# Kernel tuning notes

Hardware: AMD Instinct MI355X
Metric: run time of the kernel (lower is better)

## Reference

```python
"""One layer of a hybrid autoregressive decoder trunk with two parallel token mixers merged by learned per-channel sigmoid gates (Griffin/Hawk-style merge), modulated by a per-sequence conditioning vector (adaLN shift/scale/gate).

Inputs:  x (BATCH, SEQ, D_MODEL) float32 residual stream, c (BATCH, D_MODEL) float32 conditioning vector, plus per-layer parameters stacked on a leading DEPTH axis.
Output:  (BATCH, SEQ, D_MODEL) updated residual stream.

Layer math:
  shift, scale, gate = split(silu(c) @ W_ada + b_ada)
  h = RMSNorm(x) * (1 + scale) + shift
  [q | k | v | z_attn | u_conv | z_conv | g] = h @ W_in          (single combined input projection)
  branch A: causal dilated sliding-window attention, 3 head groups with (window, dilation)
            = (128,1), (512,4), (2048,16), QK-RMSNorm, NoPE; group outputs combined per head
            slot by their softmax denominators; times silu(z_attn); projected to D_MODEL.
  branch B: Conformer conv module: GLU -> causal depthwise conv (31) -> LayerNorm -> swish,
            times silu(z_conv); pointwise projection to D_MODEL.
  merged = sigmoid(g_A) * y_A + sigmoid(g_B) * y_B ;  x <- x + gate * (merged @ W_out)
"""
import jax, jax.numpy as jnp
from jax import lax
import numpy as np

D_MODEL = 1024
BATCH = 8
SEQ = 4096
DEPTH = 1

HEAD_DIM = 64
DILATED_GROUPS = ((128, 1), (512, 4), (2048, 16))
N_GROUPS = 3
HEADS_PER_GROUP = 8
ATTN_HEADS = N_GROUPS * HEADS_PER_GROUP
ATTN_QKV_WIDTH = ATTN_HEADS * HEAD_DIM
ATTN_WIDTH = HEADS_PER_GROUP * HEAD_DIM
CONV_WIDTH = D_MODEL // 2
CONV_KERNEL = 31
N_BRANCHES = 2
NORM_EPS = 1e-6
SPLITS = (ATTN_QKV_WIDTH, ATTN_QKV_WIDTH, ATTN_QKV_WIDTH, ATTN_WIDTH, 2 * CONV_WIDTH, CONV_WIDTH, N_BRANCHES * D_MODEL)
IN_WIDTH = 1536 * 3 + 512 + 1024 + 512 + 2048


def rms_norm(x, w):
    xf = x.astype(jnp.float32)
    y = xf * lax.rsqrt(jnp.mean(xf * xf, axis=-1, keepdims=True) + NORM_EPS)
    return (y * w.astype(jnp.float32)).astype(x.dtype)


def layer_norm(x, w, b):
    xf = x.astype(jnp.float32)
    mu = jnp.mean(xf, axis=-1, keepdims=True)
    var = jnp.mean(jnp.square(xf - mu), axis=-1, keepdims=True)
    y = (xf - mu) * lax.rsqrt(var + NORM_EPS)
    return (y * w.astype(jnp.float32) + b.astype(jnp.float32)).astype(x.dtype)


def dilated_window_attention(q, k, v, window, dilation):
    """Causal dilated sliding window: query t attends keys t, t-d, t-2d, ..., t-window.
    q, k, v: (B, S, H, Dh). Returns out (B, S, H, Dh) float32 and log-denominator lse (B, S, H).
    Keys are gathered by stride: positions with equal t mod d form a subsequence on which the
    pattern is a contiguous window of n = window // d past positions, evaluated with banded
    128-wide blocks (current block + previous block)."""
    B, S, H, Dh = q.shape
    d = dilation
    n = window // dilation
    L = S // d
    nb = -(-L // n)
    Lp = nb * n

    def to_sub(t):
        t = t.reshape(B, L, d, H, Dh).transpose(0, 2, 1, 3, 4).reshape(B * d, L, H, Dh)
        return jnp.pad(t, ((0, 0), (0, Lp - L), (0, 0), (0, 0)))

    qs, ks, vs = to_sub(q), to_sub(k), to_sub(v)
    BD = B * d
    qb = qs.reshape(BD, nb, n, H, Dh)

    def band(t):
        tp = jnp.pad(t, ((0, 0), (n, 0), (0, 0), (0, 0))).reshape(BD, nb + 1, n, H, Dh)
        return jnp.concatenate([tp[:, :-1], tp[:, 1:]], axis=2)

    kb, vb = band(ks), band(vs)
    s = jnp.einsum('bnqhd,bnkhd->bnhqk', qb, kb).astype(jnp.float32)
    blk = jnp.arange(nb)[:, None, None]
    qi = jnp.arange(n)[None, :, None]
    kj = jnp.arange(2 * n)[None, None, :]
    dist = qi + n - kj
    valid = (dist >= 0) & (dist <= n) & (blk * n - n + kj >= 0)
    s = jnp.where(valid[None, :, None], s, -jnp.inf)
    m = jnp.max(s, axis=-1, keepdims=True)
    p = jnp.exp(s - m)
    denom = jnp.sum(p, axis=-1, keepdims=True)
    o = jnp.einsum('bnhqk,bnkhd->bnqhd', p, vb.astype(jnp.float32))
    o = o / denom.transpose(0, 1, 3, 2, 4)
    lse = (m + jnp.log(denom))[..., 0].transpose(0, 1, 3, 2)

    def from_sub(t):
        rest = t.shape[3:]
        t = t.reshape((B, d, Lp) + rest)[:, :, :L]
        t = jnp.moveaxis(t, 1, 2)
        return t.reshape((B, S) + rest)

    return from_sub(o), from_sub(lse)


def depthwise_causal_conv(u, w, b):
    C = u.shape[-1]
    y = lax.conv_general_dilated(u, w.astype(u.dtype)[:, None, :], window_strides=(1,),
                                 padding=((CONV_KERNEL - 1, 0),),
                                 dimension_numbers=('NWC', 'WIO', 'NWC'),
                                 feature_group_count=C)
    return y + b.astype(u.dtype)


def hybrid_layer(x, c, w_ada, b_ada, norm_w, w_in, b_gate, q_norm_w, k_norm_w,
                 w_attn_proj, conv_w, conv_b, conv_ln_w, conv_ln_b, w_conv_proj, w_out):
    B, S, D = x.shape
    ada = jax.nn.silu(c) @ w_ada + b_ada
    shift, scale, gate = jnp.split(ada, 3, axis=-1)
    h = rms_norm(x, norm_w) * (1 + scale[:, None, :]) + shift[:, None, :]

    proj = h @ w_in
    offsets = tuple(int(o) for o in np.cumsum(SPLITS)[:-1])
    q, k, v, z_attn, u_conv, z_conv, g = jnp.split(proj, offsets, axis=-1)

    q = rms_norm(q.reshape(B, S, N_GROUPS, HEADS_PER_GROUP, HEAD_DIM), q_norm_w) * (HEAD_DIM ** -0.5)
    k = rms_norm(k.reshape(B, S, N_GROUPS, HEADS_PER_GROUP, HEAD_DIM), k_norm_w)
    v = v.reshape(B, S, N_GROUPS, HEADS_PER_GROUP, HEAD_DIM)
    outs, lses = [], []
    for gi, (window, dilation) in enumerate(DILATED_GROUPS):
        o, lse = dilated_window_attention(q[:, :, gi], k[:, :, gi], v[:, :, gi], window, dilation)
        outs.append(o)
        lses.append(lse)
    o_all = jnp.stack(outs, axis=0)
    wts = jax.nn.softmax(jnp.stack(lses, axis=0), axis=0)
    attn = jnp.sum(wts[..., None] * o_all, axis=0).reshape(B, S, ATTN_WIDTH).astype(x.dtype)
    y_attn = (attn * jax.nn.silu(z_attn)) @ w_attn_proj

    a_half, b_half = jnp.split(u_conv, 2, axis=-1)
    glu = a_half * jax.nn.sigmoid(b_half)
    cv = depthwise_causal_conv(glu, conv_w, conv_b)
    cv = jax.nn.silu(layer_norm(cv, conv_ln_w, conv_ln_b))
    y_conv = (cv * jax.nn.silu(z_conv)) @ w_conv_proj

    g_attn, g_conv = jnp.split(g + b_gate, 2, axis=-1)
    merged = jax.nn.sigmoid(g_attn) * y_attn + jax.nn.sigmoid(g_conv) * y_conv
    return x + gate[:, None, :] * (merged @ w_out)


def setup_inputs(seed: int = 0) -> dict:
    key = jax.random.key(seed)
    ks = jax.random.split(key, 18)
    f32 = jnp.float32

    def nrm(k, shape, scale):
        return jax.random.normal(k, shape, f32) * scale

    return {
        "x": nrm(ks[0], (BATCH, SEQ, D_MODEL), 1.0),
        "c": nrm(ks[1], (BATCH, D_MODEL), 1.0),
        "w_ada": nrm(ks[2], (DEPTH, D_MODEL, 3 * D_MODEL), D_MODEL ** -0.5),
        "b_ada": nrm(ks[3], (DEPTH, 3 * D_MODEL), 0.02),
        "norm_w": 1.0 + nrm(ks[4], (DEPTH, D_MODEL), 0.02),
        "w_in": nrm(ks[5], (DEPTH, D_MODEL, IN_WIDTH), D_MODEL ** -0.5),
        "b_gate": nrm(ks[6], (DEPTH, N_BRANCHES * D_MODEL), 0.02),
        "q_norm_w": 1.0 + nrm(ks[7], (DEPTH, HEAD_DIM), 0.02),
        "k_norm_w": 1.0 + nrm(ks[8], (DEPTH, HEAD_DIM), 0.02),
        "w_attn_proj": nrm(ks[9], (DEPTH, ATTN_WIDTH, D_MODEL), ATTN_WIDTH ** -0.5),
        "conv_w": nrm(ks[10], (DEPTH, CONV_KERNEL, CONV_WIDTH), CONV_KERNEL ** -0.5),
        "conv_b": nrm(ks[11], (DEPTH, CONV_WIDTH), 0.02),
        "conv_ln_w": 1.0 + nrm(ks[12], (DEPTH, CONV_WIDTH), 0.02),
        "conv_ln_b": nrm(ks[13], (DEPTH, CONV_WIDTH), 0.02),
        "w_conv_proj": nrm(ks[14], (DEPTH, CONV_WIDTH, D_MODEL), CONV_WIDTH ** -0.5),
        "w_out": nrm(ks[15], (DEPTH, D_MODEL, D_MODEL), D_MODEL ** -0.5),
    }


def reference(x, c, w_ada, b_ada, norm_w, w_in, b_gate, q_norm_w, k_norm_w,
              w_attn_proj, conv_w, conv_b, conv_ln_w, conv_ln_b, w_conv_proj, w_out):
    for l in range(DEPTH):
        x = hybrid_layer(x, c, w_ada[l], b_ada[l], norm_w[l], w_in[l], b_gate[l],
                         q_norm_w[l], k_norm_w[l], w_attn_proj[l], conv_w[l], conv_b[l],
                         conv_ln_w[l], conv_ln_b[l], w_conv_proj[l], w_out[l])
    return x
```

## Files before the change

### kernel.hip

```cpp
#include <hip/hip_runtime.h>
#include <cstdio>
#include <cstdint>

namespace pg8 {
#define PG8_LAS __attribute__((address_space(3)))
typedef unsigned short bf16_t;
typedef short bf16x8 __attribute__((ext_vector_type(8)));
typedef float f32x4 __attribute__((ext_vector_type(4)));
typedef unsigned u32x4 __attribute__((ext_vector_type(4)));
constexpr int BM = 256, BK = 64, HALF = 128, HTB = HALF * BK * 2, STAGE_BYTES = 8 * HTB, NXCD = 8, WGM = 8;

__host__ __device__ __forceinline__ int lds_byte(int r, int c) { const int st = (r >> 4) * 2 + (c >> 5), rr = r & 15, cc = c & 31, ob = rr * 64 + cc * 2; return st * 1024 + (ob ^ (((ob >> 9) & 1) << 5)); }
__host__ __device__ __forceinline__ void stage_rc(int b, int& R, int& C) { const int st = b / 1024, sb = b % 1024, swz = sb ^ (((sb >> 9) & 1) << 5); R = (st >> 1) * 16 + swz / 64; C = (st & 1) * 32 + (swz % 64) / 2; }
__host__ __device__ __forceinline__ int perm32(int rho) { const int n = rho >> 4, i = rho & 15; return 8 * (i >> 2) + 4 * n + (i & 3); }

struct Unit { int pm, pn; };
struct Gemm { const bf16_t* A; const bf16_t* Bt; int M, N, K; };

struct StaticOrder {
    int nM, nN, nwg, G, c;
    __host__ __device__ void init(int M, int N, int G_, int c_) { nM = M / BM; nN = N / BM; nwg = nM * nN; G = G_; c = c_; }
    __host__ __device__ bool next(int i, Unit& u) const {
        const long L = (long)i * G + c; if (L >= nwg) return false;
        int wgid = (int)L; { const int q = nwg / NXCD, r = nwg % NXCD, xcd = wgid % NXCD, off = wgid / NXCD; wgid = (xcd < r ? xcd * (q + 1) : r * (q + 1) + (xcd - r) * q) + off; }
        const int nig = WGM * nN, gid = wgid / nig, fm = gid * WGM, gsz = (nM - fm) < WGM ? (nM - fm) : WGM;
        u.pm = fm + ((wgid % nig) % gsz); u.pn = (wgid % nig) / gsz; return true;
    }
    __device__ __forceinline__ void a_ready(const Unit&) const {}
    __device__ __forceinline__ void done(const Unit&) const {}
};

typedef float f32x2_t __attribute__((ext_vector_type(2))); typedef __bf16 bf16x2_t __attribute__((ext_vector_type(2)));
__device__ __forceinline__ unsigned cvt_pk_bf16(float lo, float hi) { f32x2_t v = {lo, hi}; bf16x2_t b = __builtin_convertvector(v, bf16x2_t); return __builtin_bit_cast(unsigned, b); }
__device__ __forceinline__ float bf_lo(unsigned w) { return __uint_as_float(w << 16); }
__device__ __forceinline__ float bf_hi(unsigned w) { return __uint_as_float(w & 0xffff0000u); }
__device__ __forceinline__ float sigmoidf_(float x) { return __builtin_amdgcn_rcpf(1.0f + __builtin_amdgcn_exp2f(-1.4426950408889634f * x)); }
__device__ __forceinline__ u32x4 pack8(const f32x4& a, const f32x4& b) { u32x4 w; w.x = cvt_pk_bf16(a[0], a[1]); w.y = cvt_pk_bf16(a[2], a[3]); w.z = cvt_pk_bf16(b[0], b[1]); w.w = cvt_pk_bf16(b[2], b[3]); return w; }


constexpr float QSCALE = 0.125f * 1.4426950408889634f;
constexpr float NORM_EPS = 1e-6f;
struct EpiIn {
    static constexpr bool PERM = true, AFTER_DRAIN = false; static constexpr int MIDK = 0;
    bf16_t *Q; size_t qkv_stride; bf16_t *ZA; size_t zc_off; bf16_t *GLU, *SG; const float *qw, *kw, *bgate;
    __device__ __forceinline__ void operator()(const f32x4 (&acc)[2][2][4][2], const Unit& u, int wr, int wc, int fr, int fq) const {
        const int pn = u.pn; const int rowb = u.pm * BM + wr * 64 + fr;
        if (pn < 18) {
            const int kind = pn / 6, rel = pn - kind * 6, g = rel >> 1, hb = ((rel & 1) << 2) + wc, sh = 2 * g;
            bf16_t* base = Q + (size_t)kind * qkv_stride;
            f32x4 wv[2][2];
            if (kind < 2) { const float* w = qw; if (kind == 1) w = kw; const float sc = kind == 0 ? QSCALE : 1.0f;
#pragma unroll
                for (int bj = 0; bj < 2; ++bj)
#pragma unroll
                    for (int n = 0; n < 2; ++n) wv[bj][n] = *(const f32x4*)(w + 32 * bj + 8 * fq + 4 * n) * sc; }
#pragma unroll
            for (int ai = 0; ai < 2; ++ai)
#pragma unroll
                for (int m = 0; m < 4; ++m) {
                    const int row = rowb + ai * HALF + m * 16, b = row >> 12, t = row & 4095;
                    const int tp = ((t & ((1 << sh) - 1)) << (12 - sh)) | (t >> sh);
                    bf16_t* dst = base + ((size_t)(((b * 3 + g) * 8 + hb) * 4096 + tp) * 64 + 8 * fq);
                    f32x4 v00 = acc[ai][0][m][0], v01 = acc[ai][0][m][1], v10 = acc[ai][1][m][0], v11 = acc[ai][1][m][1];
                    if (kind < 2) {
                        f32x4 q = v00 * v00 + v01 * v01 + v10 * v10 + v11 * v11; float ss = (q[0] + q[1]) + (q[2] + q[3]);
                        ss += __shfl_xor(ss, 16); ss += __shfl_xor(ss, 32);
                        const float rstd = __builtin_amdgcn_rsqf(ss * (1.0f / 64.0f) + NORM_EPS);
                        v00 = v00 * rstd * wv[0][0]; v01 = v01 * rstd * wv[0][1]; v10 = v10 * rstd * wv[1][0]; v11 = v11 * rstd * wv[1][1];
                    }
                    __builtin_nontemporal_store(pack8(v00, v01), (u32x4*)(dst)); __builtin_nontemporal_store(pack8(v10, v11), (u32x4*)(dst + 32));
                }
        } else if (pn < 20 || (pn >= 24 && pn < 26)) {
            bf16_t* base = ZA + (pn < 20 ? (size_t)0 : zc_off); const int rel = pn < 20 ? pn - 18 : pn - 24; const int col0 = rel * BM + wc * 32 + 8 * fq;
#pragma unroll
            for (int ai = 0; ai < 2; ++ai)
#pragma unroll
                for (int m = 0; m < 4; ++m) { bf16_t* dst = base + (size_t)(rowb + ai * HALF + m * 16) * 512 + col0;
#pragma unroll
                    for (int bj = 0; bj < 2; ++bj) { f32x4 a = acc[ai][bj][m][0], b = acc[ai][bj][m][1];
#pragma unroll
                        for (int i = 0; i < 4; ++i) { a[i] = a[i] * sigmoidf_(a[i]); b[i] = b[i] * sigmoidf_(b[i]); }
                        __builtin_nontemporal_store(pack8(a, b), (u32x4*)(dst + bj * HALF)); } }
        } else if (pn < 24) {
            const int col0 = (pn - 20) * HALF + wc * 32 + 8 * fq;
#pragma unroll
            for (int ai = 0; ai < 2; ++ai)
#pragma unroll
                for (int m = 0; m < 4; ++m) { bf16_t* dst = GLU + (size_t)(rowb + ai * HALF + m * 16) * 512 + col0;
                    f32x4 a0 = acc[ai][0][m][0], a1 = acc[ai][0][m][1]; const f32x4 b0 = acc[ai][1][m][0], b1 = acc[ai][1][m][1];
#pragma unroll
                    for (int i = 0; i < 4; ++i) { a0[i] = a0[i] * sigmoidf_(b0[i]); a1[i] = a1[i] * sigmoidf_(b1[i]); }
                    __builtin_nontemporal_store(pack8(a0, a1), (u32x4*)(dst)); }
        } else {
            const int lc0 = (pn - 26) * BM + wc * 64 + 16 * fq;
            f32x4 bv[2][2];
#pragma unroll
            for (int bj = 0; bj < 2; ++bj)
#pragma unroll
                for (int n = 0; n < 2; ++n) bv[bj][n] = *(const f32x4*)(bgate + lc0 + 8 * bj + 4 * n);
#pragma unroll
            for (int ai = 0; ai < 2; ++ai)
#pragma unroll
                for (int m = 0; m < 4; ++m) { unsigned char* dst = (unsigned char*)SG + (size_t)(rowb + ai * HALF + m * 16) * 2048 + lc0;
                    u32x4 w;
#pragma unroll
                    for (int bj = 0; bj < 2; ++bj) { f32x4 a = acc[ai][bj][m][0] + bv[bj][0], b = acc[ai][bj][m][1] + bv[bj][1];
                        unsigned wa = 0u, wb = 0u;
#pragma unroll
                        for (int i = 0; i < 4; ++i) { wa = __builtin_amdgcn_cvt_pk_u8_f32(sigmoidf_(a[i]) * 255.0f, i, wa); wb = __builtin_amdgcn_cvt_pk_u8_f32(sigmoidf_(b[i]) * 255.0f, i, wb); }
                        if (bj == 0) { w.x = wa; w.y = wb; } else { w.z = wa; w.w = wb; } }
                    __builtin_nontemporal_store(w, (u32x4*)dst); }
        }
    }
};
struct EpiMerge2 {
    static constexpr bool PERM = true, AFTER_DRAIN = false; static constexpr int MIDK = 8;
    const unsigned char* SG; bf16_t* OUT;
    __device__ __forceinline__ void mid(f32x4 (&acc)[2][2][4][2], const Unit& u, int wr, int wc, int fr, int fq) const {
        asm volatile("" : "+v"(fr), "+v"(fq));
        const int rowb = u.pm * BM + wr * 64 + fr, col0 = u.pn * BM + wc * 32 + 8 * fq;
        typedef unsigned u32x2 __attribute__((ext_vector_type(2)));
#pragma unroll
        for (int ai = 0; ai < 2; ++ai)
#pragma unroll
            for (int m = 0; m < 4; ++m) { const size_t row = (size_t)(rowb + ai * HALF + m * 16);
#pragma unroll
                for (int bj = 0; bj < 2; ++bj) {
                    const u32x2 ga = *(const u32x2*)(SG + row * 2048 + col0 + bj * HALF), gc = *(const u32x2*)(SG + row * 2048 + 1024 + col0 + bj * HALF);
                    f32x4& a = acc[ai][bj][m][0]; f32x4& b = acc[ai][bj][m][1];
#pragma unroll
                    for (int i = 0; i < 4; ++i) {
                        a[i] *= (float)((ga.x >> (8 * i)) & 255u) * __builtin_amdgcn_rcpf(fmaxf((float)((gc.x >> (8 * i)) & 255u), 0.5f));
                        b[i] *= (float)((ga.y >> (8 * i)) & 255u) * __builtin_amdgcn_rcpf(fmaxf((float)((gc.y >> (8 * i)) & 255u), 0.5f)); } }
                if (m & 1) asm volatile("" ::: "memory"); }
    }
    __device__ __forceinline__ void operator()(const f32x4 (&acc)[2][2][4][2], const Unit& u, int wr, int wc, int fr, int fq) const {
        asm volatile("" : "+v"(fr), "+v"(fq));
        const int rowb = u.pm * BM + wr * 64 + fr, col0 = u.pn * BM + wc * 32 + 8 * fq;
        typedef unsigned u32x2 __attribute__((ext_vector_type(2)));
#pragma unroll
        for (int ai = 0; ai < 2; ++ai) {
            u32x2 gw[4][2];
#pragma unroll
            for (int m = 0; m < 4; ++m)
#pragma unroll
                for (int bj = 0; bj < 2; ++bj) gw[m][bj] = *(const u32x2*)(SG + (size_t)(rowb + ai * HALF + m * 16) * 2048 + 1024 + col0 + bj * HALF);
#pragma unroll
            for (int m = 0; m < 4; ++m) { const size_t row = (size_t)(rowb + ai * HALF + m * 16);
#pragma unroll
                for (int bj = 0; bj < 2; ++bj) { const u32x2 g2 = gw[m][bj];
                    f32x4 a = acc[ai][bj][m][0], b = acc[ai][bj][m][1];
#pragma unroll
                    for (int i = 0; i < 4; ++i) { a[i] *= fmaxf((float)((g2.x >> (8 * i)) & 255u), 0.5f) * (1.0f / 255.0f); b[i] *= fmaxf((float)((g2.y >> (8 * i)) & 255u), 0.5f) * (1.0f / 255.0f); }
                    *(u32x4*)(OUT + row * 1024 + col0 + bj * HALF) = pack8(a, b); } }
        }
    }
};
struct EpiOut {
    static constexpr bool PERM = true, AFTER_DRAIN = false; static constexpr int MIDK = 0;
    const float* X; float* OUT; const float* ADA; PG8_LAS unsigned char* scr;
    __device__ __forceinline__ void operator()(const f32x4 (&acc)[2][2][4][2], const Unit& u, int wr, int wc, int fr, int fq) const {
        asm volatile("" : "+v"(fr), "+v"(fq));
        const int r8 = 2 * fq + (fr >> 3), c8 = fr & 7;
        const int rowb = u.pm * BM + wr * 64 + r8, col0 = u.pn * BM + wc * 32 + 4 * c8; const int b = (u.pm * BM) >> 12;
        PG8_LAS unsigned char* w0 = scr + fr * 128 + 16 * ((2 * fq) ^ (fr & 7)); PG8_LAS unsigned char* w1 = scr + fr * 128 + 16 * ((2 * fq + 1) ^ (fr & 7));
        const PG8_LAS unsigned char* r0 = scr + r8 * 128 + 16 * (c8 ^ (r8 & 7)); const PG8_LAS unsigned char* r1 = r0 + 8 * 128;
        f32x4 gv[2];
#pragma unroll
        for (int bj = 0; bj < 2; ++bj) gv[bj] = *(const f32x4*)(ADA + (size_t)b * 3072 + 2048 + col0 + bj * HALF);
#pragma unroll
        for (int ai = 0; ai < 2; ++ai) {
            f32x4 xv[4][2][2];
#pragma unroll
            for (int m = 0; m < 4; ++m) { const size_t off = (size_t)(rowb + ai * HALF + m * 16) * 1024 + col0;
#pragma unroll
                for (int bj = 0; bj < 2; ++bj)
#pragma unroll
                    for (int h = 0; h < 2; ++h) xv[m][bj][h] = *(const f32x4*)(X + off + (size_t)h * 8 * 1024 + bj * HALF); }
#pragma unroll
            for (int m = 0; m < 4; ++m) { const size_t off = (size_t)(rowb + ai * HALF + m * 16) * 1024 + col0;
#pragma unroll
                for (int bj = 0; bj < 2; ++bj) {
                    *(PG8_LAS f32x4*)w0 = acc[ai][bj][m][0]; *(PG8_LAS f32x4*)w1 = acc[ai][bj][m][1];
                    const f32x4 t0 = *(const PG8_LAS f32x4*)r0, t1 = *(const PG8_LAS f32x4*)r1;
                    *(f32x4*)(OUT + off + bj * HALF) = xv[m][bj][0] + gv[bj] * t0;
                    *(f32x4*)(OUT + off + (size_t)8 * 1024 + bj * HALF) = xv[m][bj][1] + gv[bj] * t1; } }
        }
    }
};

template <class Epi, class Sched, bool ALIGN_EPI = false, bool SP2 = false>
__device__ __forceinline__ void gemm_phase(PG8_LAS unsigned char* lds, const Gemm g, const Sched& S, const Epi& E) {
    const int tid = threadIdx.x, wid = __builtin_amdgcn_readfirstlane(tid >> 6), lane = tid & 63, wr = wid >> 2, wc = wid & 3, fr = lane & 15, fq = lane >> 4;
    const int K = g.K, nt = K / BK;
    unsigned voffA[2], voffB[2];
#pragma unroll
    for (int i = 0; i < 2; ++i) { int R, C; stage_rc(tid * 16 + i * 8192, R, C); const int Rb = Epi::PERM ? ((R & ~31) + perm32(R & 31)) : R;
        voffA[i] = (unsigned)(R * K + C) * 2u; voffB[i] = (unsigned)(Rb * K + C) * 2u; }
    const size_t kstep = (size_t)(BK * 2);
    const size_t hstep = (size_t)HALF * K * 2;
    const size_t tstep = 2 * hstep;
    const unsigned ldsw = (unsigned)wid * 1024u;
    const int aoff = lds_byte(wr * 64 + fr, fq * 8), boff = lds_byte(wc * 32 + fr, fq * 8);
#define PG8_SA(b, h) (((b) * 2 + (h)) * HTB)
#define PG8_SB(b, h) ((4 + (b) * 2 + (h)) * HTB)
#define PG8_STAGE(bufoff, gbase, voff) do { _Pragma("unroll") for (int _i = 0; _i < 2; ++_i) \
        __builtin_amdgcn_global_load_lds((const unsigned*)((const char*)(gbase) + (voff)[_i]), (PG8_LAS unsigned*)(lds + (bufoff) + ldsw + _i * 8192), 16, 0, 0); } while (0)
// ... 163 lines not shown
    unsigned sum, cnt, mine, sp = 0u;
    for (;;) {
        sum = 0u; cnt = 0u; mine = 0u;
#pragma unroll
        for (unsigned j = 0; j < 16; ++j) { const unsigned c = xb_ld(&bar[XB_XCNT(j)]); sum += c; cnt += (c > 0u) ? 1u : 0u; mine = (j == x) ? c : mine; }
        if (sum == G) break;
        __builtin_amdgcn_s_sleep(1);
        if ((++sp & 255u) == 0u) { if (xb_ld(&bar[XB_TMO])) break; if (sp > XB_SPIN_CAP) { atomicAdd(&bar[XB_TMO], 1u); break; } }
    }
    nloc = mine > 0u ? mine : 1u; nx = cnt > 0u ? cnt : 1u;
}
__device__ __forceinline__ void xcd_barrier(const XcdBarrier& b) {
    asm volatile("s_waitcnt vmcnt(0)" ::: "memory");
    __syncthreads();
    if (threadIdx.x == 0) {
        unsigned* bar = b.bar;
        __builtin_amdgcn_s_waitcnt(0);
        unsigned nloc = b.st[0], nx = b.st[1];
        if (nloc == 0u) { xcd_barrier_complete(bar, b.x, nloc, nx); b.st[0] = nloc; b.st[1] = nx; }
        const unsigned old = xb_add(&bar[XB_XSUB(b.x)], 1u);
        const unsigned gen = old / nloc;
        if (old + 1u == (gen + 1u) * nloc) {
            __builtin_amdgcn_fence(__ATOMIC_RELEASE, "agent");
            asm volatile("s_waitcnt vmcnt(0)" ::: "memory");
            const unsigned og = xb_add(&bar[XB_TOP], 1u);
            const unsigned tg = og / nx;
            if (og + 1u == (tg + 1u) * nx) xb_add(&bar[XB_TOPGEN], 1u);
            else XB_SPIN(xb_ld(&bar[XB_TOPGEN]) == tg, bar);
            __builtin_amdgcn_fence(__ATOMIC_ACQUIRE, "agent");
            xb_add(&bar[XB_XGEN(b.x)], 1u);
            asm volatile("s_waitcnt vmcnt(0)" ::: "memory");
        } else {
            XB_SPIN(xb_ld(&bar[XB_XGEN(b.x)]) == gen, bar);
            __builtin_amdgcn_fence(__ATOMIC_ACQUIRE, "agent");
            asm volatile("s_waitcnt vmcnt(0)" ::: "memory");
        }
    }
    __syncthreads();
}

__device__ __forceinline__ float wave_sum(float v) {
#pragma unroll
    for (int o = 1; o < 64; o <<= 1) v += __shfl_xor(v, o);
    return v;
}
__device__ __forceinline__ unsigned f2bf(float f) { unsigned u = __builtin_bit_cast(unsigned, f); return (u + 0x7fffu + ((u >> 16) & 1u)) >> 16; }
__device__ __forceinline__ unsigned pk2(float lo, float hi) { return f2bf(lo) | (f2bf(hi) << 16); }

__device__ __forceinline__ int win_phys(int n0) {
    if (n0 < 4608) { const int reg = n0 / 1536, c = n0 - reg * 1536, head = c >> 6, dh = (c >> 5) & 1; return (reg * 6 + (head >> 2)) * 256 + 128 * dh + 32 * (head & 3); }
    if (n0 >= 5120 && n0 < 6144) { const int c = n0 - 5120, half = c >> 9, cc = c & 511; return (20 + (cc >> 7)) * 256 + 128 * half + (cc & 127); }
    return n0;
}
__device__ __forceinline__ int win_phys_g(int n) { const int c = n - 6656, cl = c & 255; return 6656 + (c & ~255) + 128 * ((cl >> 3) & 1) + 32 * (cl >> 6) + 8 * ((cl >> 4) & 3) + (cl & 7); }
template <bool WIN>
__device__ __forceinline__ void p0_transpose_item(const float* W, int K, int N, bf16* WT, LAS float* scr, int item, int lane, int ldt = 0) {
    if (ldt == 0) ldt = K;
    const int nblk = N / 32, kb = item / nblk, nb = item % nblk, k0 = 64 * kb, n0 = 32 * nb;
    const int prow = WIN ? win_phys(n0) : n0;
#pragma unroll 8
    for (int i = 0; i < 32; ++i) { const int kk = 2 * i + (lane >> 5); scr[kk * 33 + (lane & 31)] = __builtin_nontemporal_load(W + (size_t)(k0 + kk) * N + n0 + (lane & 31)); }
    LDS_WAIT(); asm volatile("" ::: "memory");
    const int c = lane & 7;
#pragma unroll
    for (int j = 0; j < 4; ++j) { const int n = (lane >> 3) + 8 * j; const LAS float* s = scr + (8 * c) * 33 + n;
        v4u o; o.x = pk2(s[0 * 33], s[1 * 33]); o.y = pk2(s[2 * 33], s[3 * 33]); o.z = pk2(s[4 * 33], s[5 * 33]); o.w = pk2(s[6 * 33], s[7 * 33]);
        const int rown = (WIN && n0 >= 6656) ? win_phys_g(n0 + n) : prow + n;
        *(GAS v4u*)(WT + (size_t)rown * ldt + k0 + 8 * c) = o; }
    LDS_WAIT(); asm volatile("" ::: "memory");
}

struct Args { const float* in[16]; float* out; unsigned char* ws; int ph_lo, ph_hi; };
__device__ __forceinline__ int crow(int r, int hi) { return (r & 3) + 8 * (r >> 2) + 4 * hi; }
__device__ __forceinline__ s16x4 vtr(const LAS char* p) { typedef short v4i16_t __attribute__((ext_vector_type(4))); return __builtin_bit_cast(s16x4, __builtin_amdgcn_ds_read_tr16_b64_v4i16((LAS v4i16_t*)p)); }

__device__ __forceinline__ void glds16s(const void* sbase, unsigned voff, unsigned lds_dst) { unsigned keep;
    const unsigned long long sb = (unsigned long long)sbase;
    const unsigned lo = (unsigned)__builtin_amdgcn_readfirstlane((int)(unsigned)sb), hi = (unsigned)__builtin_amdgcn_readfirstlane((int)(unsigned)(sb >> 32));
    const unsigned long long sbu = ((unsigned long long)hi << 32) | lo;
    asm volatile("s_mov_b32 %0, m0\n\ts_mov_b32 m0, %3\n\ts_nop 4\n\tglobal_load_lds_dwordx4 %1, %2\n\ts_mov_b32 m0, %0" : "=&s"(keep) : "v"(voff), "s"(sbu), "s"(lds_dst) : "memory"); }
struct KTile { bf16x8 k[4]; };
struct VTile { v4u v[4]; };
__device__ __forceinline__ void load_k(KTile& T, const bf16* Kp, int row0, int r32, int hi) {
    const bf16* kr = Kp + (size_t)(row0 + r32) * HD + 8 * hi;
#pragma unroll
    for (int ks = 0; ks < 4; ++ks) T.k[ks] = *(const GAS bf16x8*)(kr + 16 * ks);
}
__device__ __forceinline__ void load_v(VTile& T, const bf16* Vp, int row0, int lane) {
#pragma unroll
    for (int i = 0; i < 4; ++i) { const int c = lane + 64 * i; T.v[i] = *(const GAS v4u*)(Vp + (size_t)(row0 + (c >> 3)) * HD + (c & 7) * 8); }
}
template <int TAU>
__device__ __forceinline__ void att_tile(const KTile& TK, const VTile& TV, const bf16x8 (&qf)[4], float& m, float& l, f32x16 (&o)[2], LAS char* vl, const LAS char* vrd, int lane, int r32, int hi) {
    f32x16 s = {};
#pragma unroll
    for (int ks = 0; ks < 4; ++ks) s = __builtin_amdgcn_mfma_f32_32x32x16_bf16(TK.k[ks], qf[ks], s, 0, 0, 0);
#pragma unroll
    for (int i = 0; i < 4; ++i) { const int c = lane + 64 * i, key = c >> 3, ch = c & 7; *(LAS v4u*)(vl + (ch >> 2) * 2048 + key * 64 + (ch & 3) * 16) = TV.v[i]; }
    if (TAU == 0) {
#pragma unroll
        for (int r = 0; r < 16; ++r) if (crow(r, hi) < r32) s[r] = -INFINITY;
    }
    if (TAU == 4) {
#pragma unroll
        for (int r = 0; r < 16; ++r) if (crow(r, hi) > r32) s[r] = -INFINITY;
    }
    float tm = fmaxf(fmaxf(s[0], s[1]), s[2]);
// ... 69 lines not shown
#pragma unroll
                        for (int b = 0; b < BATCH; ++b) a[b] += sc[b * DM + k] * w; }
#pragma unroll
                    for (int b = 0; b < BATCH; ++b) part[(wave * BATCH + b) * 64 + lane] = a[b];
                    __syncthreads();
                    { float s = b_ada[j];
#pragma unroll
                      for (int w = 0; w < NWAVES; ++w) s += part[(w * BATCH + wave) * 64 + lane];
                      ADA[(size_t)wave * ADA_N + j] = s; }
                    __syncthreads();
                }
            }
        }
        if (bx >= ADA_N / 64 || G <= ADA_N / 64) {
            LAS float* scr = (LAS float*)(lds + RING_OFF + wave * 16384);
            constexpr int I_IN = (DM / 64) * (NIN / 32), I_A = (CW / 64) * (DM / 32), I_O = (DM / 64) * (DM / 32);
            constexpr int NITEMS = I_IN + 2 * I_A + I_O;
            const int nsk = G > ADA_N / 64 ? ADA_N / 64 : 0;
            for (int it = (bx - nsk) * NWAVES + wave; it < NITEMS; it += (G - nsk) * NWAVES) {
                int r = it;
                if (r < I_IN) { p0_transpose_item<true>(w_in, DM, NIN, WIN, scr, r, lane); continue; } r -= I_IN;
                if (r < I_A) { p0_transpose_item<false>(w_attn_proj, CW, DM, W2, scr, r, lane, DM); continue; } r -= I_A;
                if (r < I_A) { p0_transpose_item<false>(w_conv_proj, CW, DM, W2 + CW, scr, r, lane, DM); continue; } r -= I_A;
                p0_transpose_item<false>(w_out, DM, DM, WO, scr, r, lane);
            }
        }
        if (BOTH(0)) GRID_BAR(0);
    }

    if (IN(1)) {
        for (int rb = gw; rb < M / 16; rb += NGW) {
            const int row0 = rb * 16, b = row0 >> 12;
            f32x4 gm[4], ga[4];
#pragma unroll
            for (int j = 0; j < 4; ++j) { const int c = 4 * lane + 256 * j;
                const f32x4 nw = *(const f32x4*)(norm_w + c), sc = *(const f32x4*)(ADA + (size_t)b * ADA_N + DM + c);
                gm[j] = nw * (sc + 1.0f); ga[j] = *(const f32x4*)(ADA + (size_t)b * ADA_N + c); }
            for (int r = 0; r < 16; ++r) {
                const GAS f32x4* xr = (const GAS f32x4*)(x + (size_t)(row0 + r) * DM) + lane;
                f32x4 v[4]; float s2 = 0.f;
#pragma unroll
                for (int j = 0; j < 4; ++j) { v[j] = __builtin_nontemporal_load(xr + 64 * j); s2 += (v[j].x * v[j].x + v[j].y * v[j].y) + (v[j].z * v[j].z + v[j].w * v[j].w); }
                const float rstd = __builtin_amdgcn_rsqf(wave_sum(s2) * (1.f / DM) + pg8::NORM_EPS);
                GAS v2u* o8 = (GAS v2u*)(HB + (size_t)(row0 + r) * DM) + lane;
#pragma unroll
                for (int j = 0; j < 4; ++j) { const f32x4 y = v[j] * rstd * gm[j] + ga[j]; v2u w; w.x = cvt_pk_bf16(y.x, y.y); w.y = cvt_pk_bf16(y.z, y.w); o8[64 * j] = w; }
            }
        }
        if (BOTH(1)) GRID_BAR(1);
    }

    if (IN(2)) {
        pg8::Gemm g{HB, WIN, M, NIN, DM}; pg8::StaticOrder S; S.init(M, NIN, G, bx);
        pg8::EpiIn E{QB, (WS_K - WS_Q) / 2, ZA, (WS_ZC - WS_ZA) / 2, GLU, SG, q_norm_w, k_norm_w, b_gate};
        pg8::gemm_phase<pg8::EpiIn, pg8::StaticOrder, true, true>(lds + RING_OFF, g, S, E);
        if (BOTH(2)) GRID_BAR(2);
    }

    if (IN(3)) {
        {
            LAS unsigned* in32 = (LAS unsigned*)lds;
            LAS float* ot = (LAS float*)(lds + 65536);
            const int cp = tid & 255, th = tid >> 8;
            float w0[CK], w1[CK];
#pragma unroll
            for (int j = 0; j < CK; ++j) { const f32x2 w = *(const f32x2*)(conv_w + j * CW + 2 * cp); w0[j] = w.x; w1[j] = w.y; }
            const f32x2 cb = *(const f32x2*)(conv_b + 2 * cp);
            v4u pf[8];
#define CONV_FETCH(TILE) { const int b_ = (TILE) >> 7, t0_ = ((TILE) & 127) * 32; \
                _Pragma("unroll") for (int i = 0; i < 8; ++i) { int c = tid + 512 * i; c = c < 62 * 64 ? c : 62 * 64 - 1; const int r = c >> 6, ch = c & 63, t = t0_ - 30 + r; \
                    v4u val = *(const GAS v4u*)(GLU + ((size_t)b_ * SEQ + (t < 0 ? 0 : t)) * CW + ch * 8); if (t < 0) val = (v4u){0u, 0u, 0u, 0u}; pf[i] = val; } }
            if (bx < M / 32) CONV_FETCH(bx)
            for (int tile = bx; tile < M / 32; tile += G) {
                const int b = tile >> 7, t0 = (tile & 127) * 32; const size_t row0 = (size_t)b * SEQ + t0;
#pragma unroll
                for (int i = 0; i < 8; ++i) { const int c = tid + 512 * i; if (c < 62 * 64) *(LAS v4u*)(lds + (size_t)c * 16) = pf[i]; }
                v4u zc[4];
#pragma unroll
                for (int q = 0; q < 4; ++q) zc[q] = *(const GAS v4u*)(ZC + (row0 + wave + 8 * q) * CW + lane * 8);
                __syncthreads();
                { const int nt_ = tile + G < M / 32 ? tile + G : tile; CONV_FETCH(nt_) }
                unsigned xs[46];
#pragma unroll
                for (int i = 0; i < 46; ++i) xs[i] = in32[(th * 16 + i) * 256 + cp];
#pragma unroll
                for (int tl = 0; tl < 16; ++tl) { float a0 = cb.x, a1 = cb.y;
#pragma unroll
                    for (int j = 0; j < CK; ++j) { const unsigned xv = xs[tl + j]; a0 += w0[j] * bf_lo(xv); a1 += w1[j] * bf_hi(xv); }
                    *(LAS f32x2*)(ot + (th * 16 + tl) * CW + 2 * cp) = (f32x2){a0, a1}; }
                __syncthreads();
                {
                    const f32x4 lw0 = *(const f32x4*)(conv_ln_w + lane * 8), lw1 = *(const f32x4*)(conv_ln_w + lane * 8 + 4);
                    const f32x4 lb0 = *(const f32x4*)(conv_ln_b + lane * 8), lb1 = *(const f32x4*)(conv_ln_b + lane * 8 + 4);
#pragma unroll
                    for (int q = 0; q < 4; ++q) { const int tl = wave + 8 * q;
                        f32x4 v0 = *(const LAS f32x4*)(ot + tl * CW + lane * 8), v1 = *(const LAS f32x4*)(ot + tl * CW + lane * 8 + 4);
                        const float mean = wave_sum((v0.x + v0.y) + (v0.z + v0.w) + (v1.x + v1.y) + (v1.z + v1.w)) * (1.f / CW);
                        v0 = v0 - mean; v1 = v1 - mean;
                        const float var = wave_sum((v0.x * v0.x + v0.y * v0.y) + (v0.z * v0.z + v0.w * v0.w) + (v1.x * v1.x + v1.y * v1.y) + (v1.z * v1.z + v1.w * v1.w)) * (1.f / CW);
                        const float rstd = __builtin_amdgcn_rsqf(var + pg8::NORM_EPS);
                        v0 = v0 * rstd * lw0 + lb0; v1 = v1 * rstd * lw1 + lb1;
                        const v4u zq = zc[q];
                        const float z[8] = {bf_lo(zq.x), bf_hi(zq.x), bf_lo(zq.y), bf_hi(zq.y), bf_lo(zq.z), bf_hi(zq.z), bf_lo(zq.w), bf_hi(zq.w)};
#pragma unroll
                        for (int i = 0; i < 4; ++i) { v0[i] = v0[i] * sigmoidf_(v0[i]) * z[i]; v1[i] = v1[i] * sigmoidf_(v1[i]) * z[4 + i]; }
                        *(GAS v4u*)(A2 + (row0 + tl) * DM + CW + lane * 8) = pg8::pack8(v0, v1); }
                }
// ... 87 lines not shown
                    const int chn = ch + G < NCH ? ch + G : ch, bhn = chn >> 4, resn = chn & 15; const size_t basen = (size_t)(((bhn >> 3) * 3 + 2) * 8 + (bhn & 7)) * SEQ * HD;
                    const int kbuf = kpar ? ATT_K1 : ATT_K0, knext = kpar ? ATT_K0 : ATT_K1;
                    if (ch == vcu) asm volatile("s_waitcnt vmcnt(0)" ::: "memory");
                    asm volatile("" : "+v"(qf[0]), "+v"(qf[1]), "+v"(qf[2]), "+v"(qf[3]));
                    ATT_BAR();
                    ATT_DMA(true, VB + base, res * 256, 0, 8, ATT_V, false);
                    if (ch + G < NCH) { ATT_DMA(false, KB + basen, resn * 256, 0, 8, knext, true);
                        ATT_ROUND(2, res * 256, 32 * wave, 32 * wave - 128, wave - 4, kbuf, 4, res, PB + (size_t)bh * SEQ * HD, PL + (size_t)bh * SEQ, 0, 4, QB + basen, resn * 256 + 32 * wave + r32); }
                    else { ATT_ROUND(2, res * 256, 32 * wave, 32 * wave - 128, wave - 4, kbuf, 4, res, PB + (size_t)bh * SEQ * HD, PL + (size_t)bh * SEQ, 0, 0, QB + basen, resn * 256 + 32 * wave + r32); }
#pragma unroll
                    for (int ks = 0; ks < 4; ++ks) qf[ks] = qn[ks];
                }
                asm volatile("s_waitcnt vmcnt(0)" ::: "memory"); ATT_BAR();
            }
            GRID_BAR(6);
            for (int item = vcu; item < BATCH * HPG * 4; item += G) {
                const int span = item & 3, h = (item >> 2) & 7, b = item >> 5, bh = b * 8 + h;
                bf16* pbo = PB + (size_t)bh * SEQ * HD; float* pbl = PL + (size_t)bh * SEQ;
                const size_t base1 = (size_t)((b * 3 + 1) * 8 + h) * SEQ * HD, base0 = (size_t)((b * 3 + 0) * 8 + h) * SEQ * HD;
#define ITEM_RND(RD, G_, BASE_, RROW_, QB0_, TSH_, TOK0_) const int G_ = (RD) < 4 ? 1 : 0; const size_t BASE_ = (RD) < 4 ? base1 : base0; \
                const int RROW_ = (RD) < 4 ? (RD) * 1024 : 0, QB0_ = (RD) < 4 ? (span << 8) : (span << 10) + (((RD) - 4) << 8), TSH_ = (RD) < 4 ? 2 : 0, TOK0_ = (RD) < 4 ? (RD) : 0;
                { ITEM_RND(0, g_, base_, rrow_, qb0_, tsh_, tok0_)
                  ATT_LOAD_Q(qf, QB + base_, rrow_ + qb0_ + 32 * wave + r32);
                  asm volatile("s_waitcnt vmcnt(0)" ::: "memory"); ATT_BAR();
                  ATT_DMA(false, KB + base_, rrow_, qb0_ - 128, 12, ATT_K0, false); }
                for (int rd = 0; rd < 8; ++rd) {
                    ITEM_RND(rd, g, base, rrow, qb0, tsh, tok0)
                    const int rdn = rd + 1 < 8 ? rd + 1 : rd; ITEM_RND(rdn, gn, basen, rrown, qb0n, tshn, tok0n)
                    const int kbuf = (rd & 1) ? ATT_K1 : ATT_K0, knext = (rd & 1) ? ATT_K0 : ATT_K1;
                    if (rd == 0 || rd == 4) asm volatile("s_waitcnt vmcnt(0)" ::: "memory");
                    asm volatile("" : "+v"(qf[0]), "+v"(qf[1]), "+v"(qf[2]), "+v"(qf[3]));
                    ATT_BAR();
                    ATT_DMA(true, VB + base, rrow, qb0 - 128, 12, ATT_V, false);
                    if (rd + 1 < 8) { ATT_DMA(false, KB + basen, rrown, qb0n - 128, 12, knext, true);
                        ATT_ROUND(g, rrow, qb0 + 32 * wave, qb0 + 32 * wave - 128, wave, kbuf, tsh, tok0, pbo, pbl, (size_t)b * SEQ, 6, QB + basen, rrown + qb0n + 32 * wave + r32); }
                    else { ATT_ROUND(g, rrow, qb0 + 32 * wave, qb0 + 32 * wave - 128, wave, kbuf, tsh, tok0, pbo, pbl, (size_t)b * SEQ, 0, QB + basen, rrown + qb0n + 32 * wave + r32); }
#pragma unroll
                    for (int ks = 0; ks < 4; ++ks) qf[ks] = qn[ks];
                }
#undef ITEM_RND
            }
            asm volatile("s_waitcnt vmcnt(0)" ::: "memory"); ATT_BAR();
#undef ATT_BAR
#undef ATT_DMA
#undef ATT_ROUND
#undef ATT_LOAD_Q
#undef ATT_LOAD_P
        }
        if (BOTH(3)) GRID_BAR(3);
    }

    if (IN(4)) {
        { pg8::Gemm g{A2, W2, M, DM, DM}; pg8::StaticOrder S; S.init(M, DM, G, bx);
          pg8::EpiMerge2 E{(const unsigned char*)SG, MG};
          pg8::gemm_phase<pg8::EpiMerge2, pg8::StaticOrder, true, true>(lds + RING_OFF, g, S, E); }
        if (BOTH(4)) GRID_BAR(4);
    }

    if (IN(5)) {
        pg8::Gemm g{MG, WO, M, DM, DM}; pg8::StaticOrder S; S.init(M, DM, G, bx);
        pg8::EpiOut E{x, out, ADA, lds + RING_OFF + RING_BYTES + wave * 2048};
        pg8::gemm_phase<pg8::EpiOut, pg8::StaticOrder, true, true>(lds + RING_OFF, g, S, E);
    }
#undef IN
#undef BOTH
}

extern "C" void kernel_launch(void* const* d_in, const int* in_sizes, int n_in, void* d_out, int out_size, void* d_ws, size_t ws_size, hipStream_t stream) {
    static int grid = 0;
    if (grid == 0) {
        if (n_in != 16 || in_sizes[0] != M * DM || out_size != M * DM || ws_size < WS_END) { fprintf(stderr, "kernel_launch: unexpected shapes (n_in %d, in0 %d, out %d, ws %zu)\n", n_in, n_in > 0 ? in_sizes[0] : -1, out_size, ws_size); grid = -1; return; }
        int dev = 0, cus = 0, per_cu = 0;
        if (hipGetDevice(&dev) != hipSuccess || hipDeviceGetAttribute(&cus, hipDeviceAttributeMultiprocessorCount, dev) != hipSuccess) { grid = -1; return; }
        if (hipFuncSetAttribute((const void*)mega_fwd, hipFuncAttributeMaxDynamicSharedMemorySize, LDS_BYTES) != hipSuccess) { fprintf(stderr, "kernel_launch: hipFuncSetAttribute failed\n"); grid = -1; return; }
        if (hipOccupancyMaxActiveBlocksPerMultiprocessor(&per_cu, (const void*)mega_fwd, NWAVES * 64, LDS_BYTES) != hipSuccess || per_cu < 1) { fprintf(stderr, "kernel_launch: occupancy query says %d\n", per_cu); (void)hipGetLastError(); per_cu = 1; }
        if (per_cu > 1) per_cu = 1;
        grid = cus * per_cu;
    }
    if (grid < 0) return;
    (void)hipMemsetAsync((char*)d_ws + WS_CTL, 0, CTL_ZERO_BYTES, stream);
    Args a{};
    for (int i = 0; i < 16; ++i) a.in[i] = (const float*)d_in[i];
    a.out = (float*)d_out; a.ws = (unsigned char*)d_ws;
    a.ph_lo = 0; a.ph_hi = N_PHASES;
    hipLaunchKernelGGL(mega_fwd, dim3(grid), dim3(NWAVES * 64), LDS_BYTES, stream, a);
}
```

Before: 875.8 us.

## Transpose epilogue fragments through LDS and store gates in fragment-native layout

Epilogues of the input projection and merge GEMM now pass packed bf16 fragments through a small per-wave LDS scratch, so each lane writes a full 16-byte row segment and global stores coalesce better. The sigmoid gate buffer is stored in a layout that matches the MMA fragments, so the merge GEMM reads one 16-byte vector per fragment instead of scattered 8-byte loads. The column permutation of the gate weights is removed to match. This adds LDS traffic and extra address math in the epilogues, and the correctness of the scratch reuse depends on its sync.

```diff
diff --git a/kernel.hip b/kernel.hip
--- a/kernel.hip
+++ b/kernel.hip
@@ -40,11 +40,17 @@
 
 constexpr float QSCALE = 0.125f * 1.4426950408889634f;
 constexpr float NORM_EPS = 1e-6f;
+#define PG8_XPOSE(P0, P1, T0, T1) do { *(PG8_LAS u32x4*)xw0 = (P0); *(PG8_LAS u32x4*)xw1 = (P1); T0 = *(const PG8_LAS u32x4*)xr0; T1 = *(const PG8_LAS u32x4*)(xr0 + 1024); } while (0)
+#define PG8_XPOSE_ADDR PG8_LAS unsigned char* xw0 = scr + fr * 128 + 16 * (fq ^ (fr & 7)); PG8_LAS unsigned char* xw1 = scr + fr * 128 + 16 * ((4 + fq) ^ (fr & 7)); \
+        const int r8 = 2 * fq + (fr >> 3), c8 = fr & 7; const PG8_LAS unsigned char* xr0 = scr + r8 * 128 + 16 * (c8 ^ (r8 & 7));
+__device__ __forceinline__ size_t sg_frag(int pm, int t, int ai, int m, int wave, int lane) { return ((((((size_t)pm * 8 + t) * 2 + ai) * 4 + m) * 8 + wave) * 64 + lane) * 16; }
 struct EpiIn {
     static constexpr bool PERM = true, AFTER_DRAIN = false; static constexpr int MIDK = 0;
-    bf16_t *Q; size_t qkv_stride; bf16_t *ZA; size_t zc_off; bf16_t *GLU, *SG; const float *qw, *kw, *bgate;
+    bf16_t *Q; size_t qkv_stride; bf16_t *ZA; size_t zc_off; bf16_t *GLU; unsigned char* SG; const float *qw, *kw, *bgate; PG8_LAS unsigned char* scr;
     __device__ __forceinline__ void operator()(const f32x4 (&acc)[2][2][4][2], const Unit& u, int wr, int wc, int fr, int fq) const {
-        const int pn = u.pn; const int rowb = u.pm * BM + wr * 64 + fr;
+        const int pn = u.pn;
+        PG8_XPOSE_ADDR
+        const int rown = u.pm * BM + wr * 64 + r8;
         if (pn < 18) {
             const int kind = pn / 6, rel = pn - kind * 6, g = rel >> 1, hb = ((rel & 1) << 2) + wc, sh = 2 * g;
             bf16_t* base = Q + (size_t)kind * qkv_stride;
@@ -58,9 +64,6 @@
             for (int ai = 0; ai < 2; ++ai)
 #pragma unroll
                 for (int m = 0; m < 4; ++m) {
-                    const int row = rowb + ai * HALF + m * 16, b = row >> 12, t = row & 4095;
-                    const int tp = ((t & ((1 << sh) - 1)) << (12 - sh)) | (t >> sh);
-                    bf16_t* dst = base + ((size_t)(((b * 3 + g) * 8 + hb) * 4096 + tp) * 64 + 8 * fq);
                     f32x4 v00 = acc[ai][0][m][0], v01 = acc[ai][0][m][1], v10 = acc[ai][1][m][0], v11 = acc[ai][1][m][1];
                     if (kind < 2) {
                         f32x4 q = v00 * v00 + v01 * v01 + v10 * v10 + v11 * v11; float ss = (q[0] + q[1]) + (q[2] + q[3]);
@@ -68,40 +71,52 @@
                         const float rstd = __builtin_amdgcn_rsqf(ss * (1.0f / 64.0f) + NORM_EPS);
                         v00 = v00 * rstd * wv[0][0]; v01 = v01 * rstd * wv[0][1]; v10 = v10 * rstd * wv[1][0]; v11 = v11 * rstd * wv[1][1];
                     }
-                    __builtin_nontemporal_store(pack8(v00, v01), (u32x4*)(dst)); __builtin_nontemporal_store(pack8(v10, v11), (u32x4*)(dst + 32));
+                    u32x4 t0, t1; PG8_XPOSE(pack8(v00, v01), pack8(v10, v11), t0, t1);
+#pragma unroll
+                    for (int h = 0; h < 2; ++h) { const int row = rown + ai * HALF + m * 16 + 8 * h, b = row >> 12, t = row & 4095;
+                        const int tp = ((t & ((1 << sh) - 1)) << (12 - sh)) | (t >> sh);
+                        __builtin_nontemporal_store(h ? t1 : t0, (u32x4*)(base + ((size_t)(((b * 3 + g) * 8 + hb) * 4096 + tp) * 64 + 8 * c8))); }
                 }
         } else if (pn < 20 || (pn >= 24 && pn < 26)) {
-            bf16_t* base = ZA + (pn < 20 ? (size_t)0 : zc_off); const int rel = pn < 20 ? pn - 18 : pn - 24; const int col0 = rel * BM + wc * 32 + 8 * fq;
+            bf16_t* base = ZA + (pn < 20 ? (size_t)0 : zc_off); const int rel = pn < 20 ? pn - 18 : pn - 24; const int colN = rel * BM + wc * 32 + (c8 >> 2) * HALF + 8 * (c8 & 3);
 #pragma unroll
             for (int ai = 0; ai < 2; ++ai)
 #pragma unroll
-                for (int m = 0; m < 4; ++m) { bf16_t* dst = base + (size_t)(rowb + ai * HALF + m * 16) * 512 + col0;
+                for (int m = 0; m < 4; ++m) { u32x4 p[2];
 #pragma unroll
                     for (int bj = 0; bj < 2; ++bj) { f32x4 a = acc[ai][bj][m][0], b = acc[ai][bj][m][1];
 #pragma unroll
                         for (int i = 0; i < 4; ++i) { a[i] = a[i] * sigmoidf_(a[i]); b[i] = b[i] * sigmoidf_(b[i]); }
-                        __builtin_nontemporal_store(pack8(a, b), (u32x4*)(dst + bj * HALF)); } }
+                        p[bj] = pack8(a, b); }
+                    u32x4 t0, t1; PG8_XPOSE(p[0], p[1], t0, t1);
+                    bf16_t* dst = base + (size_t)(rown + ai * HALF + m * 16) * 512 + colN;
+                    __builtin_nontemporal_store(t0, (u32x4*)dst); __builtin_nontemporal_store(t1, (u32x4*)(dst + 8 * 512)); }
         } else if (pn < 24) {
-            const int col0 = (pn - 20) * HALF + wc * 32 + 8 * fq;
+            const int colN = (pn - 20) * HALF + wc * 32 + 8 * (c8 & 3);
 #pragma unroll
             for (int ai = 0; ai < 2; ++ai)
 #pragma unroll
-                for (int m = 0; m < 4; ++m) { bf16_t* dst = GLU + (size_t)(rowb + ai * HALF + m * 16) * 512 + col0;
-                    f32x4 a0 = acc[ai][0][m][0], a1 = acc[ai][0][m][1]; const f32x4 b0 = acc[ai][1][m][0], b1 = acc[ai][1][m][1];
-#pragma unroll
-                    for (int i = 0; i < 4; ++i) { a0[i] = a0[i] * sigmoidf_(b0[i]); a1[i] = a1[i] * sigmoidf_(b1[i]); }
-                    __builtin_nontemporal_store(pack8(a0, a1), (u32x4*)(dst)); }
+                for (int mp = 0; mp < 2; ++mp) { u32x4 p[2];
+#pragma unroll
+                    for (int q = 0; q < 2; ++q) { const int m = 2 * mp + q;
+                        f32x4 a0 = acc[ai][0][m][0], a1 = acc[ai][0][m][1]; const f32x4 b0 = acc[ai][1][m][0], b1 = acc[ai][1][m][1];
+#pragma unroll
+                        for (int i = 0; i < 4; ++i) { a0[i] = a0[i] * sigmoidf_(b0[i]); a1[i] = a1[i] * sigmoidf_(b1[i]); }
+                        p[q] = pack8(a0, a1); }
+                    u32x4 t0, t1; PG8_XPOSE(p[0], p[1], t0, t1);
+                    bf16_t* dst = GLU + (size_t)(rown + ai * HALF + (2 * mp + (c8 >> 2)) * 16) * 512 + colN;
+                    __builtin_nontemporal_store(t0, (u32x4*)dst); __builtin_nontemporal_store(t1, (u32x4*)(dst + 8 * 512)); }
         } else {
-            const int lc0 = (pn - 26) * BM + wc * 64 + 16 * fq;
+            const int t = pn - 26; const int gc0 = t * BM + wc * 32 + 8 * fq;
             f32x4 bv[2][2];
 #pragma unroll
             for (int bj = 0; bj < 2; ++bj)
 #pragma unroll
-                for (int n = 0; n < 2; ++n) bv[bj][n] = *(const f32x4*)(bgate + lc0 + 8 * bj + 4 * n);
+                for (int n = 0; n < 2; ++n) bv[bj][n] = *(const f32x4*)(bgate + gc0 + HALF * bj + 4 * n);
 #pragma unroll
             for (int ai = 0; ai < 2; ++ai)
 #pragma unroll
-                for (int m = 0; m < 4; ++m) { unsigned char* dst = (unsigned char*)SG + (size_t)(rowb + ai * HALF + m * 16) * 2048 + lc0;
+                for (int m = 0; m < 4; ++m) {
                     u32x4 w;
 #pragma unroll
                     for (int bj = 0; bj < 2; ++bj) { f32x4 a = acc[ai][bj][m][0] + bv[bj][0], b = acc[ai][bj][m][1] + bv[bj][1];
@@ -109,50 +124,52 @@
 #pragma unroll
                         for (int i = 0; i < 4; ++i) { wa = __builtin_amdgcn_cvt_pk_u8_f32(sigmoidf_(a[i]) * 255.0f, i, wa); wb = __builtin_amdgcn_cvt_pk_u8_f32(sigmoidf_(b[i]) * 255.0f, i, wb); }
                         if (bj == 0) { w.x = wa; w.y = wb; } else { w.z = wa; w.w = wb; } }
-                    __builtin_nontemporal_store(w, (u32x4*)dst); }
+                    __builtin_nontemporal_store(w, (u32x4*)(SG + sg_frag(u.pm, t, ai, m, wr * 4 + wc, fq * 16 + fr))); }
         }
     }
 };
 struct EpiMerge2 {
     static constexpr bool PERM = true, AFTER_DRAIN = false; static constexpr int MIDK = 8;
-    const unsigned char* SG; bf16_t* OUT;
+    const unsigned char* SG; bf16_t* OUT; PG8_LAS unsigned char* scr;
     __device__ __forceinline__ void mid(f32x4 (&acc)[2][2][4][2], const Unit& u, int wr, int wc, int fr, int fq) const {
         asm volatile("" : "+v"(fr), "+v"(fq));
-        const int rowb = u.pm * BM + wr * 64 + fr, col0 = u.pn * BM + wc * 32 + 8 * fq;
-        typedef unsigned u32x2 __attribute__((ext_vector_type(2)));
+        const int wave = wr * 4 + wc, lane = fq * 16 + fr;
 #pragma unroll
         for (int ai = 0; ai < 2; ++ai)
 #pragma unroll
-            for (int m = 0; m < 4; ++m) { const size_t row = (size_t)(rowb + ai * HALF + m * 16);
+            for (int m = 0; m < 4; ++m) {
+                const u32x4 ga = *(const u32x4*)(SG + sg_frag(u.pm, u.pn, ai, m, wave, lane)), gc = *(const u32x4*)(SG + sg_frag(u.pm, u.pn + 4, ai, m, wave, lane));
 #pragma unroll
                 for (int bj = 0; bj < 2; ++bj) {
-                    const u32x2 ga = *(const u32x2*)(SG + row * 2048 + col0 + bj * HALF), gc = *(const u32x2*)(SG + row * 2048 + 1024 + col0 + bj * HALF);
+                    const unsigned gax = bj ? ga.z : ga.x, gay = bj ? ga.w : ga.y, gcx = bj ? gc.z : gc.x, gcy = bj ? gc.w : gc.y;
                     f32x4& a = acc[ai][bj][m][0]; f32x4& b = acc[ai][bj][m][1];
 #pragma unroll
                     for (int i = 0; i < 4; ++i) {
-                        a[i] *= (float)((ga.x >> (8 * i)) & 255u) * __builtin_amdgcn_rcpf(fmaxf((float)((gc.x >> (8 * i)) & 255u), 0.5f));
-                        b[i] *= (float)((ga.y >> (8 * i)) & 255u) * __builtin_amdgcn_rcpf(fmaxf((float)((gc.y >> (8 * i)) & 255u), 0.5f)); } }
+                        a[i] *= (float)((gax >> (8 * i)) & 255u) * __builtin_amdgcn_rcpf(fmaxf((float)((gcx >> (8 * i)) & 255u), 0.5f));
+                        b[i] *= (float)((gay >> (8 * i)) & 255u) * __builtin_amdgcn_rcpf(fmaxf((float)((gcy >> (8 * i)) & 255u), 0.5f)); } }
                 if (m & 1) asm volatile("" ::: "memory"); }
     }
     __device__ __forceinline__ void operator()(const f32x4 (&acc)[2][2][4][2], const Unit& u, int wr, int wc, int fr, int fq) const {
         asm volatile("" : "+v"(fr), "+v"(fq));
-        const int rowb = u.pm * BM + wr * 64 + fr, col0 = u.pn * BM + wc * 32 + 8 * fq;
-        typedef unsigned u32x2 __attribute__((ext_vector_type(2)));
+        const int wave = wr * 4 + wc, lane = fq * 16 + fr;
+        PG8_XPOSE_ADDR
+        const int rown = u.pm * BM + wr * 64 + r8, colN = u.pn * BM + wc * 32 + (c8 >> 2) * HALF + 8 * (c8 & 3);
 #pragma unroll
         for (int ai = 0; ai < 2; ++ai) {
-            u32x2 gw[4][2];
-#pragma unroll
-            for (int m = 0; m < 4; ++m)
-#pragma unroll
-                for (int bj = 0; bj < 2; ++bj) gw[m][bj] = *(const u32x2*)(SG + (size_t)(rowb + ai * HALF + m * 16) * 2048 + 1024 + col0 + bj * HALF);
-#pragma unroll
-            for (int m = 0; m < 4; ++m) { const size_t row = (size_t)(rowb + ai * HALF + m * 16);
-#pragma unroll
-                for (int bj = 0; bj < 2; ++bj) { const u32x2 g2 = gw[m][bj];
+            u32x4 gw[4];
+#pragma unroll
+            for (int m = 0; m < 4; ++m) gw[m] = *(const u32x4*)(SG + sg_frag(u.pm, u.pn + 4, ai, m, wave, lane));
+#pragma unroll
+            for (int m = 0; m < 4; ++m) { u32x4 p[2];
+#pragma unroll
+                for (int bj = 0; bj < 2; ++bj) { const unsigned gx = bj ? gw[m].z : gw[m].x, gy = bj ? gw[m].w : gw[m].y;
                     f32x4 a = acc[ai][bj][m][0], b = acc[ai][bj][m][1];
 #pragma unroll
-                    for (int i = 0; i < 4; ++i) { a[i] *= fmaxf((float)((g2.x >> (8 * i)) & 255u), 0.5f) * (1.0f / 255.0f); b[i] *= fmaxf((float)((g2.y >> (8 * i)) & 255u), 0.5f) * (1.0f / 255.0f); }
-                    *(u32x4*)(OUT + row * 1024 + col0 + bj * HALF) = pack8(a, b); } }
+                    for (int i = 0; i < 4; ++i) { a[i] *= fmaxf((float)((gx >> (8 * i)) & 255u), 0.5f) * (1.0f / 255.0f); b[i] *= fmaxf((float)((gy >> (8 * i)) & 255u), 0.5f) * (1.0f / 255.0f); }
+                    p[bj] = pack8(a, b); }
+                u32x4 t0, t1; PG8_XPOSE(p[0], p[1], t0, t1);
+                bf16_t* dst = OUT + (size_t)(rown + ai * HALF + m * 16) * 1024 + colN;
+                *(u32x4*)dst = t0; *(u32x4*)(dst + 8 * 1024) = t1; }
         }
     }
 };
@@ -422,7 +439,7 @@
     if (n0 >= 5120 && n0 < 6144) { const int c = n0 - 5120, half = c >> 9, cc = c & 511; return (20 + (cc >> 7)) * 256 + 128 * half + (cc & 127); }
     return n0;
 }
-__device__ __forceinline__ int win_phys_g(int n) { const int c = n - 6656, cl = c & 255; return 6656 + (c & ~255) + 128 * ((cl >> 3) & 1) + 32 * (cl >> 6) + 8 * ((cl >> 4) & 3) + (cl & 7); }
+__device__ __forceinline__ int win_phys_g(int n) { return n; }
 template <bool WIN>
 __device__ __forceinline__ void p0_transpose_item(const float* W, int K, int N, bf16* WT, LAS float* scr, int item, int lane, int ldt = 0) {
     if (ldt == 0) ldt = K;
@@ -598,7 +615,7 @@
 
     if (IN(2)) {
         pg8::Gemm g{HB, WIN, M, NIN, DM}; pg8::StaticOrder S; S.init(M, NIN, G, bx);
-        pg8::EpiIn E{QB, (WS_K - WS_Q) / 2, ZA, (WS_ZC - WS_ZA) / 2, GLU, SG, q_norm_w, k_norm_w, b_gate};
+        pg8::EpiIn E{QB, (WS_K - WS_Q) / 2, ZA, (WS_ZC - WS_ZA) / 2, GLU, (unsigned char*)SG, q_norm_w, k_norm_w, b_gate, lds + RING_OFF + RING_BYTES + wave * 2048};
         pg8::gemm_phase<pg8::EpiIn, pg8::StaticOrder, true, true>(lds + RING_OFF, g, S, E);
         if (BOTH(2)) GRID_BAR(2);
     }
@@ -792,7 +809,7 @@
 
     if (IN(4)) {
         { pg8::Gemm g{A2, W2, M, DM, DM}; pg8::StaticOrder S; S.init(M, DM, G, bx);
-          pg8::EpiMerge2 E{(const unsigned char*)SG, MG};
+          pg8::EpiMerge2 E{(const unsigned char*)SG, MG, lds + RING_OFF + RING_BYTES + wave * 2048};
           pg8::gemm_phase<pg8::EpiMerge2, pg8::StaticOrder, true, true>(lds + RING_OFF, g, S, E); }
         if (BOTH(4)) GRID_BAR(4);
     }
```

Result: no change. 866.2 us (-1.1%).
